# Kernel optimization log

Measured on AMD Instinct MI355X. Metric: run time of the kernel, lower is better.

The kernel has to match this reference:

```python
import math
import jax, jax.numpy as jnp
from jax import lax

D_MODEL = 2048
BATCH = 8
SEQ = 2048
DEPTH = 2

CTX_LEN = 256
GRID_W = 64
MLP_HIDDEN = 4 * D_MODEL
NORM_EPS = 1e-6
NEG_INF = -1e30
ROPE_BASE = 10000.0
N_EVEN = (DEPTH + 1) // 2
N_ODD = DEPTH // 2

NA_HEADS = 8
NA_HEAD_DIM = 128
NA_WIDTH = NA_HEADS * NA_HEAD_DIM
NA_WIN_ROWS = 8
NA_WIN_COLS = 16
NA_QCOLS = 16
NA_KCOLS = NA_QCOLS + NA_WIN_COLS

S5_WIDTH = D_MODEL // 2
S5_GROUP = 16
S5_GROUPS = S5_WIDTH // S5_GROUP
S5_STATE = 64
S5_DT_MIN = 1e-3
S5_DT_MAX = 1e-1

AB_IN = 3 * NA_WIDTH + S5_WIDTH
AB_OUT = NA_WIDTH + S5_WIDTH

GLA_HEADS = 4
GLA_DK = D_MODEL // 2 // GLA_HEADS
GLA_DV = D_MODEL // GLA_HEADS
GLA_QK = GLA_HEADS * GLA_DK
GLA_VW = GLA_HEADS * GLA_DV
GLA_RANK = 16
GLA_TAU = 16.0
GLA_CHUNK = 64
GLA_IN = 2 * GLA_QK + 2 * GLA_VW + 2 * GLA_RANK


def rmsnorm(x, g):
    xf = x.astype(jnp.float32)
    return xf * lax.rsqrt(jnp.mean(xf * xf, axis=-1, keepdims=True) + NORM_EPS) * g.astype(jnp.float32)


def modulate(h, shift, scale):
    return h * (1.0 + scale) + shift


def sq_relu_mlp(h, w1, w2):
    return jnp.square(jax.nn.relu(h @ w1)) @ w2


def rope_1d(x, pos):
    d = x.shape[-1]
    freqs = ROPE_BASE ** (-jnp.arange(0, d, 2, dtype=jnp.float32) / d)
    ang = pos[:, None] * freqs[None, :]
    cos = jnp.cos(ang)[None, :, None, :]
    sin = jnp.sin(ang)[None, :, None, :]
    x1, x2 = x[..., : d // 2], x[..., d // 2:]
    return jnp.concatenate([x1 * cos - x2 * sin, x1 * sin + x2 * cos], axis=-1)


def axial_rope(x, row_pos, col_pos):
    half = x.shape[-1] // 2
    return jnp.concatenate([rope_1d(x[..., :half], row_pos), rope_1d(x[..., half:], col_pos)], axis=-1)


def ctx_attention(q, k, v):
    s = jnp.einsum('bqhd,bkhd->bhqk', q, k) * q.shape[-1] ** -0.5
    return jnp.einsum('bhqk,bkhd->bqhd', jax.nn.softmax(s, axis=-1), v)


def neighbourhood_attention(q, k, v, kc, vc, rel_bias):
    B, S, H, dh = q.shape
    L = kc.shape[1]
    rows = S // GRID_W
    wh = min(NA_WIN_ROWS, rows)
    n_cb = GRID_W // NA_QCOLS
    scale = dh ** -0.5
    qg = q.reshape(B, rows, GRID_W, H, dh)
    kg = k.reshape(B, rows, GRID_W, H, dh)
    vg = v.reshape(B, rows, GRID_W, H, dh)

    def block(idx):
        r = idx // n_cb
        c0 = (idx % n_cb) * NA_QCOLS
        rs = jnp.clip(r - wh // 2, 0, rows - wh)
        ks0 = jnp.clip(c0 - NA_WIN_COLS // 2, 0, GRID_W - NA_KCOLS)
        qb = lax.dynamic_slice(qg, (0, r, c0, 0, 0), (B, 1, NA_QCOLS, H, dh))[:, 0]
        kb = lax.dynamic_slice(kg, (0, rs, ks0, 0, 0), (B, wh, NA_KCOLS, H, dh)).reshape(B, wh * NA_KCOLS, H, dh)
        vb = lax.dynamic_slice(vg, (0, rs, ks0, 0, 0), (B, wh, NA_KCOLS, H, dh)).reshape(B, wh * NA_KCOLS, H, dh)
        qcols = c0 + jnp.arange(NA_QCOLS)
        kcols = ks0 + jnp.arange(NA_KCOLS)
        krows = rs + jnp.arange(wh)
        win_start = jnp.clip(qcols - NA_WIN_COLS // 2, 0, GRID_W - NA_WIN_COLS)
        col_ok = (kcols[None, :] >= win_start[:, None]) & (kcols[None, :] < win_start[:, None] + NA_WIN_COLS)
        ri = krows - r + NA_WIN_ROWS - 1
        ci = jnp.clip(kcols[None, :] - qcols[:, None] + NA_WIN_COLS - 1, 0, 2 * NA_WIN_COLS - 2)
        bias = rel_bias[:, ri[:, None, None], ci[None, :, :]]
        bias = bias.transpose(0, 2, 1, 3).reshape(H, NA_QCOLS, wh * NA_KCOLS).astype(jnp.float32)
        mask = jnp.broadcast_to(col_ok[:, None, :], (NA_QCOLS, wh, NA_KCOLS)).reshape(NA_QCOLS, wh * NA_KCOLS)
        s_win = jnp.einsum('bqhd,bkhd->bhqk', qb, kb) * scale + bias
        s_win = jnp.where(mask, s_win, NEG_INF)
        s_ctx = jnp.einsum('bqhd,blhd->bhql', qb, kc) * scale
        p = jax.nn.softmax(jnp.concatenate([s_ctx, s_win], axis=-1), axis=-1)
        return (jnp.einsum('bhql,blhd->bqhd', p[..., :L], vc)
                + jnp.einsum('bhqk,bkhd->bqhd', p[..., L:], vb))

    out = lax.map(block, jnp.arange(rows * n_cb))
    out = out.reshape(rows, n_cb, B, NA_QCOLS, H, dh).transpose(2, 0, 1, 3, 4, 5)
    return out.reshape(B, S, H, dh)


def s5_discretize(lam_re, lam_im, log_dt, b_re, b_im):
    f32 = jnp.float32
    lam_re, lam_im = lam_re.astype(f32), lam_im.astype(f32)
    b_re, b_im = b_re.astype(f32), b_im.astype(f32)
    dt = jnp.exp(log_dt.astype(f32))[:, None]
    mag = jnp.exp(lam_re * dt)
    a_re = mag * jnp.cos(lam_im * dt)
    a_im = mag * jnp.sin(lam_im * dt)
    den = lam_re * lam_re + lam_im * lam_im
    f_re = ((a_re - 1.0) * lam_re + a_im * lam_im) / den
    f_im = (a_im * lam_re - (a_re - 1.0) * lam_im) / den
    bb_re = f_re[..., None] * b_re - f_im[..., None] * b_im
    bb_im = f_re[..., None] * b_im + f_im[..., None] * b_re
    return a_re, a_im, bb_re, bb_im


def _complex_linear_combine(e1, e2):
    a1r, a1i, b1r, b1i = e1
    a2r, a2i, b2r, b2i = e2
    return (a1r * a2r - a1i * a2i,
            a1r * a2i + a1i * a2r,
            a2r * b1r - a2i * b1i + b2r,
            a2r * b1i + a2i * b1r + b2i)


def s5_scan(u, lam_re, lam_im, log_dt, b_re, b_im, c_re, c_im, h0_re, h0_im, reverse):
    a_re, a_im, bb_re, bb_im = s5_discretize(lam_re, lam_im, log_dt, b_re, b_im)
    bu_re = jnp.einsum('btgc,gpc->btgp', u, bb_re)
    bu_im = jnp.einsum('btgc,gpc->btgp', u, bb_im)
    first = -1 if reverse else 0
    last = 0 if reverse else -1
    bu_re = bu_re.at[:, first].add(a_re * h0_re - a_im * h0_im)
    bu_im = bu_im.at[:, first].add(a_re * h0_im + a_im * h0_re)
    T = u.shape[1]
    ar = jnp.broadcast_to(a_re, (1, T) + a_re.shape)
    ai = jnp.broadcast_to(a_im, (1, T) + a_im.shape)
    _, _, h_re, h_im = lax.associative_scan(_complex_linear_combine, (ar, ai, bu_re, bu_im),
                                            reverse=reverse, axis=1)
    y = (jnp.einsum('btgp,gcp->btgc', h_re, c_re.astype(jnp.float32))
         - jnp.einsum('btgp,gcp->btgc', h_im, c_im.astype(jnp.float32)))
    return y, h_re[:, last], h_im[:, last]


def s5_bidirectional(ul, uc, lam_re, lam_im, log_dt, b_re, b_im, c_re, c_im, d_skip, glu_w, glu_b, ctx_out):
    B = ul.shape[0]
    grp = lambda u: u.reshape(u.shape[0], u.shape[1], S5_GROUPS, S5_GROUP).astype(jnp.float32)
    ul_g, uc_g = grp(ul), grp(uc)
    zero = jnp.zeros((B, S5_GROUPS, S5_STATE), jnp.float32)
    yl = 0.0
    yc = 0.0
    for dr, rev in enumerate((False, True)):
        prm = (lam_re[dr], lam_im[dr], log_dt[dr], b_re[dr], b_im[dr], c_re[dr], c_im[dr])
        ycd, hr, hi = s5_scan(uc_g, *prm, zero, zero, rev)
        yld, _, _ = s5_scan(ul_g, *prm, hr, hi, rev)
        yl = yl + yld
        yc = yc + ycd

    def finish(y, u):
        y = y.reshape(u.shape) + d_skip * u
        gl = jax.nn.gelu(y, approximate=False)
        return gl * jax.nn.sigmoid(gl @ glu_w + glu_b)

    return finish(yl, ul), (finish(yc, uc) if ctx_out else None)


def ab_mixer(hl, hc, w_in, w_out, rel_bias, lam_re, lam_im, log_dt, b_re, b_im, c_re, c_im,
             d_skip, glu_w, glu_b, ctx_out):
    B, S, _ = hl.shape
    L = hc.shape[1]
    cuts = [NA_WIDTH, 2 * NA_WIDTH, 3 * NA_WIDTH]
    ql, kl, vl, ul = jnp.split(hl @ w_in, cuts, axis=-1)
    qc, kc, vc, uc = jnp.split(hc @ w_in, cuts, axis=-1)
    heads = lambda z: z.reshape(z.shape[0], z.shape[1], NA_HEADS, NA_HEAD_DIM)
    kc_h, vc_h = heads(kc), heads(vc)
    na_l = neighbourhood_attention(heads(ql), heads(kl), heads(vl), kc_h, vc_h, rel_bias).reshape(B, S, NA_WIDTH)
    s5_l, s5_c = s5_bidirectional(ul, uc, lam_re, lam_im, log_dt, b_re, b_im, c_re, c_im,
                                  d_skip, glu_w, glu_b, ctx_out)
    yl = jnp.concatenate([na_l, s5_l], axis=-1) @ w_out
    if not ctx_out:
        return yl, None
    na_c = ctx_attention(heads(qc), kc_h, vc_h).reshape(B, L, NA_WIDTH)
    yc = jnp.concatenate([na_c, s5_c], axis=-1) @ w_out
    return yl, yc


def gla_chunked(q, k, v, log_a, s0):
    B, T, H, dk = q.shape
    dv = v.shape[-1]
    n = T // GLA_CHUNK
    q = q.reshape(B, n, GLA_CHUNK, H, dk)
    k = k.reshape(B, n, GLA_CHUNK, H, dk)
    v = v.reshape(B, n, GLA_CHUNK, H, dv)
    bc = jnp.cumsum(log_a.reshape(B, n, GLA_CHUNK, H, dk), axis=2)
    b_last = bc[:, :, -1:]
    q_in = q * jnp.exp(bc)
    k_in = k * jnp.exp(-bc)
    k_end = k * jnp.exp(b_last - bc)
    causal = jnp.tril(jnp.ones((GLA_CHUNK, GLA_CHUNK), dtype=bool))
    att = jnp.where(causal, jnp.einsum('bnihd,bnjhd->bnhij', q_in, k_in), 0.0)
    o_intra = jnp.einsum('bnhij,bnjhv->bnihv', att, v)
    decay = jnp.exp(b_last[:, :, 0])

    def step(state, xs):
        qi, ke, vv, dec = xs
        o = jnp.einsum('blhd,bhdv->blhv', qi, state)
        state = dec[..., None] * state + jnp.einsum('blhd,blhv->bhdv', ke, vv)
        return state, o

    xs = tuple(jnp.moveaxis(t, 1, 0) for t in (q_in, k_end, v, decay))
    s_fin, o_inter = lax.scan(step, s0, xs)
    o = o_intra + jnp.moveaxis(o_inter, 0, 1)
    return o.reshape(B, T, H, dv), s_fin


def gla_chunked_reverse(q, k, v, log_a, s0):
    o, s_fin = gla_chunked(jnp.flip(q, 1), jnp.flip(k, 1), jnp.flip(v, 1), jnp.flip(log_a, 1), s0)
    return jnp.flip(o, 1), s_fin


def gla_mixer(hl, hc, row_pos, col_pos, w_in, w_a2, b_a, norm_g, w_out, ctx_out):
    cuts = [GLA_QK, 2 * GLA_QK, 2 * GLA_QK + GLA_VW, 2 * GLA_QK + 2 * GLA_VW]

    def project(h):
        B, T, _ = h.shape
        q, k, v, g, a = jnp.split(h @ w_in, cuts, axis=-1)
        q = q.reshape(B, T, GLA_HEADS, GLA_DK).astype(jnp.float32) * GLA_DK ** -0.5
        k = k.reshape(B, T, GLA_HEADS, GLA_DK).astype(jnp.float32)
        v = v.reshape(B, T, GLA_HEADS, GLA_DV).astype(jnp.float32)
        g = g.reshape(B, T, GLA_HEADS, GLA_DV)
        log_a = [jax.nn.log_sigmoid((a[..., d * GLA_RANK:(d + 1) * GLA_RANK] @ w_a2[d] + b_a[d])
# ... rest of the reference not shown
```

## Files before the change

### kernel.hip

```cpp
#include <hip/hip_runtime.h>
#include <hip/hip_cooperative_groups.h>
#include <cstdio>
#include <cstdint>
namespace cg = cooperative_groups;
namespace pg8 {
#define PG8_LAS __attribute__((address_space(3)))
typedef unsigned short bf16_t;
typedef short bf16x8 __attribute__((ext_vector_type(8)));
typedef float f32x4 __attribute__((ext_vector_type(4)));
typedef unsigned u32x4 __attribute__((ext_vector_type(4)));
constexpr int BM = 256, BK = 64, HALF = 128, HTB = HALF * BK * 2  , STAGE_BYTES = 8 * HTB, NXCD = 8, WGM = 8;

__host__ __device__ __forceinline__ int lds_byte(int r, int c) { const int st = (r >> 4) * 2 + (c >> 5), rr = r & 15, cc = c & 31, ob = rr * 64 + cc * 2; return st * 1024 + (ob ^ (((ob >> 9) & 1) << 5)); }
__host__ __device__ __forceinline__ void stage_rc(int b, int& R, int& C) { const int st = b / 1024, sb = b % 1024, swz = sb ^ (((sb >> 9) & 1) << 5); R = (st >> 1) * 16 + swz / 64; C = (st & 1) * 32 + (swz % 64) / 2; }
__host__ __device__ __forceinline__ int perm32(int rho) { const int n = rho >> 4, i = rho & 15; return 8 * (i >> 2) + 4 * n + (i & 3); }

struct Unit { int pm, pn, ks; };
struct Gemm { const bf16_t* A; const bf16_t* Bt; int M, N, K, KL; };

struct StaticOrder {
    int nM, nN, nwg, G, c;
    __host__ __device__ void init(int M, int N, int G_, int c_) { nM = M / BM; nN = N / BM; nwg = nM * nN; G = G_; c = c_; }
    __host__ __device__ bool next(int i, Unit& u) const {
        const long L = (long)i * G + c; if (L >= nwg) return false;
// ... 193 lines not shown
        int colt = u.pn * 256; const int t = colt / split_cols; colt -= t * split_cols;
        bf16_t* base = t == 0 ? O0 : (t == 1 ? O1 : (t == 2 ? O2 : O3)); const int ld = t == 3 ? ld3 : ld0;
        const int row0 = u.pm * 256 + wr * 64 + fr, col0 = colt + wc * 32 + 8 * fq;
#pragma unroll
        for (int ai = 0; ai < 2; ++ai)
#pragma unroll
            for (int m = 0; m < 4; ++m) { bf16_t* rowp = base + (size_t)(row0 + ai * 128 + m * 16) * ld + col0;
#pragma unroll
                for (int bj = 0; bj < 2; ++bj) { f32x4 v0 = acc[ai][bj][m][0], v1 = acc[ai][bj][m][1];
                    if (act) {
#pragma unroll
                        for (int e = 0; e < 4; ++e) { float a = fmaxf(v0[e], 0.f), b = fmaxf(v1[e], 0.f); v0[e] = a * a; v1[e] = b * b; } }
                    u32x4 w; w.x = pk_bf16(v0[0], v0[1]); w.y = pk_bf16(v0[2], v0[3]); w.z = pk_bf16(v1[0], v1[1]); w.w = pk_bf16(v1[2], v1[3]);
                    *(u32x4*)(rowp + bj * 128) = w; } }
    }
};
struct EpiGlu {
    static constexpr bool PERM = true, AFTER_DRAIN = false;
    const bf16_t* GL; const float* bias; bf16_t* MIX;
    __device__ __forceinline__ void operator()(const f32x4 (&acc)[2][2][4][2], const pg8::Unit& u, int wr, int wc, int fr, int fq) const {
        const int row0 = u.pm * 256 + wr * 64 + fr, col0 = u.pn * 256 + wc * 32 + 8 * fq;
#pragma unroll
        for (int bj = 0; bj < 2; ++bj) { const int col = col0 + bj * 128;
            const f32x4 b0 = *(const f32x4*)(bias + col), b1 = *(const f32x4*)(bias + col + 4);
#pragma unroll
            for (int ai = 0; ai < 2; ++ai)
#pragma unroll
                for (int m = 0; m < 4; ++m) { const size_t row = (size_t)(row0 + ai * 128 + m * 16);
                    const u32x4 g = *(const u32x4*)(GL + row * 1024 + col);
                    const f32x4 v0 = acc[ai][bj][m][0] + b0, v1 = acc[ai][bj][m][1] + b1;
                    float gl[8] = {bf_lo(g.x), bf_hi(g.x), bf_lo(g.y), bf_hi(g.y), bf_lo(g.z), bf_hi(g.z), bf_lo(g.w), bf_hi(g.w)};
                    float o[8];
#pragma unroll
                    for (int e = 0; e < 4; ++e) { o[e] = gl[e] * __builtin_amdgcn_rcpf(1.f + __expf(-v0[e])); o[4 + e] = gl[4 + e] * __builtin_amdgcn_rcpf(1.f + __expf(-v1[e])); }
                    u32x4 w; w.x = pk_bf16(o[0], o[1]); w.y = pk_bf16(o[2], o[3]); w.z = pk_bf16(o[4], o[5]); w.w = pk_bf16(o[6], o[7]);
                    *(u32x4*)(MIX + row * 2048 + 1024 + col) = w; } }
    }
};
struct EpiResid {
    static constexpr bool PERM = true, AFTER_DRAIN = false;
    const float *inL, *inC; float *outL, *outC; const float* gate;
    __device__ __forceinline__ void operator()(const f32x4 (&acc)[2][2][4][2], const pg8::Unit& u, int wr, int wc, int fr, int fq) const {
        const int r0 = u.pm * 256; const bool lat = r0 < ML;
        const char* in = (const char*)(lat ? inL + (size_t)r0 * DM : inC + (size_t)(r0 - ML) * DM);
        char* out = (char*)(lat ? outL + (size_t)r0 * DM : outC + (size_t)(r0 - ML) * DM);
        const char* gp = (const char*)(gate + (size_t)(lat ? (r0 >> 11) : 8) * 12288);
        const unsigned colb = (unsigned)(u.pn * 256 + wc * 32 + 8 * fq) * 4u;
        const unsigned rowb = (unsigned)(wr * 64 + fr) * (unsigned)(DM * 4) + colb;
#pragma unroll
        for (int bj = 0; bj < 2; ++bj) {
            const f32x4 g0 = *(const f32x4*)(gp + colb + bj * 512), g1 = *(const f32x4*)(gp + colb + bj * 512 + 16);
#pragma unroll
            for (int ai = 0; ai < 2; ++ai)
#pragma unroll
                for (int m = 0; m < 4; ++m) { const unsigned off = rowb + (unsigned)((ai * 128 + m * 16) * DM * 4 + bj * 512);
                    const f32x4 x0 = *(const f32x4*)(in + off), x1 = *(const f32x4*)(in + off + 16);
                    *(f32x4*)(out + off) = x0 + g0 * acc[ai][bj][m][0];
                    *(f32x4*)(out + off + 16) = x1 + g1 * acc[ai][bj][m][1]; } }
    }
};

struct EpiPart {
    static constexpr bool PERM = true, AFTER_DRAIN = false;
    float* P;
    __device__ __forceinline__ void operator()(const f32x4 (&acc)[2][2][4][2], const pg8::Unit& u, int wr, int wc, int fr, int fq) const {
        char* out = (char*)(P + ((size_t)u.ks * MC + (size_t)(u.pm * 256 - ML)) * DM);
        const unsigned colb = (unsigned)(u.pn * 256 + wc * 32 + 8 * fq) * 4u;
// ... 159 lines not shown
    const int fr = lane & 15, fq = lane >> 4;
    const int pg = dir * 64 + g;
    const float* LR = p.in[14] + pg * 64; const float* LI = p.in[15] + pg * 64;
    const float dt = expf(p.in[16][pg]);
    const float* BR = p.in[17] + (size_t)pg * 1024; const float* BI = p.in[18] + (size_t)pg * 1024;
    const float* CR = p.in[19] + (size_t)pg * 1024; const float* CI = p.in[20] + (size_t)pg * 1024;
    float ar, ai; { float t0, t1; s5_disc(LR[lane], LI[lane], dt, ar, ai, t0, t1); }
    bf16x8 bbA[8];
#pragma unroll
    for (int q = 0; q < 8; ++q) {
        const int sg = q * 16 + fr, pp = sg >> 1, part = sg & 1;
        float a_r, a_i, f_r, f_i; s5_disc(LR[pp], LI[pp], dt, a_r, a_i, f_r, f_i);
        u32x4 w = {0u, 0u, 0u, 0u};
        if (fq < 2) {
            const f32x4 br0 = *(const f32x4*)(BR + pp * 16 + fq * 8), br1 = *(const f32x4*)(BR + pp * 16 + fq * 8 + 4);
            const f32x4 bi0 = *(const f32x4*)(BI + pp * 16 + fq * 8), bi1 = *(const f32x4*)(BI + pp * 16 + fq * 8 + 4);
            f32x4 v0, v1;
            if (part == 0) { v0 = br0 * f_r - bi0 * f_i; v1 = br1 * f_r - bi1 * f_i; } else { v0 = bi0 * f_r + br0 * f_i; v1 = bi1 * f_r + br1 * f_i; }
            w.x = pk_bf16(v0[0], v0[1]); w.y = pk_bf16(v0[2], v0[3]); w.z = pk_bf16(v1[0], v1[1]); w.w = pk_bf16(v1[2], v1[3]);
        }
        bbA[q] = __builtin_bit_cast(bf16x8, w);
    }
    bf16x8 cA[4];
#pragma unroll
    for (int kk = 0; kk < 4; ++kk) { const int p0 = kk * 16 + fq * 4;
        const f32x4 cr = *(const f32x4*)(CR + fr * 64 + p0), ci = *(const f32x4*)(CI + fr * 64 + p0);
        u32x4 w; w.x = pk_bf16(cr[0], -ci[0]); w.y = pk_bf16(cr[1], -ci[1]); w.z = pk_bf16(cr[2], -ci[2]); w.w = pk_bf16(cr[3], -ci[3]);
        cA[kk] = __builtin_bit_cast(bf16x8, w); }
    LAS float* BU = (LAS float*)wl;
    LAS unsigned* HH = (LAS unsigned*)(wl + 16 * 132 * 4);
    const bf16_t* P0 = (const bf16_t*)(p.ws + WS_PROJ0);
    bf16_t* YS = (bf16_t*)(p.ws + WS_YS5) + (size_t)dir * MT * 1024;
    float hr = 0.f, hi = 0.f;
    const float a2r = ar * ar - ai * ai, a2i = 2.f * ar * ai;
    const f32x4 z4 = {0.f, 0.f, 0.f, 0.f};
    auto rowof = [&](int ti_) { const int s = ti_ * 16 + fr;
        return dir == 0 ? (s < 256 ? ML + b * 256 + s : b * 2048 + (s - 256)) : (s < 256 ? ML + b * 256 + 255 - s : b * 2048 + 2047 - (s - 256)); };
    int row_n = rowof(0);
    u32x4 uw_n = {0u, 0u, 0u, 0u};
    if (fq < 2) uw_n = *(const u32x4*)(P0 + (size_t)row_n * P0LD + 3072 + g * 16 + fq * 8);
    for (int ti = 0; ti < 144; ++ti) {
        const int row = row_n; const bf16x8 ub = __builtin_bit_cast(bf16x8, uw_n);
        if (ti + 1 < 144) { row_n = rowof(ti + 1); if (fq < 2) uw_n = *(const u32x4*)(P0 + (size_t)row_n * P0LD + 3072 + g * 16 + fq * 8); }
#pragma unroll
        for (int q = 0; q < 8; ++q) { const f32x4 d = MFMA16(bbA[q], ub, z4); *(LAS f32x4*)(BU + fr * 132 + q * 16 + fq * 4) = d; }
        WAVE_LDS_SYNC();
        f32x2 bu[16];
#pragma unroll
        for (int t = 0; t < 16; ++t) bu[t] = *(const LAS f32x2*)(BU + t * 132 + 2 * lane);
        float hre[16], him[16];
        hre[0] = ar * hr - ai * hi + bu[0].x; him[0] = ar * hi + ai * hr + bu[0].y;
        hre[1] = ar * hre[0] - ai * him[0] + bu[1].x; him[1] = ar * him[0] + ai * hre[0] + bu[1].y;
#pragma unroll
        for (int t = 2; t < 16; ++t) { const float cx = ar * bu[t - 1].x - ai * bu[t - 1].y + bu[t].x, cy = ar * bu[t - 1].y + ai * bu[t - 1].x + bu[t].y;
            hre[t] = a2r * hre[t - 2] - a2i * him[t - 2] + cx; him[t] = a2r * him[t - 2] + a2i * hre[t - 2] + cy; }
        hr = hre[15]; hi = him[15];
#pragma unroll
        for (int t = 0; t < 16; ++t) HH[t * 68 + lane] = pk_bf16(hre[t], him[t]);
        WAVE_LDS_SYNC();
        f32x4 y = z4;
#pragma unroll
        for (int kk = 0; kk < 4; ++kk) { const bf16x8 hb = *(const LAS bf16x8*)(HH + fr * 68 + kk * 16 + fq * 4); y = MFMA16(cA[kk], hb, y); }
        u32x2 o; o.x = pk_bf16(y[0], y[1]); o.y = pk_bf16(y[2], y[3]);
        *(u32x2*)(YS + (size_t)row * 1024 + g * 16 + fq * 4) = o;
        WAVE_LDS_SYNC();
    }
}

__device__ __forceinline__ void na_item(const Params& p, int item, int lane, const LAS float* RBL) {
    const bf16_t* P0 = (const bf16_t*)(p.ws + WS_PROJ0); const bf16_t* VT = (const bf16_t*)(p.ws + WS_VT0); bf16_t* MIX = (bf16_t*)(p.ws + WS_MIX);
    const int fr = lane & 15, fq = lane >> 4;
    int b, h, c0 = 0, ks0 = 0, nwin = 0, rsA = 0, rsB = 0, rA = 0, rB = 0, qrowA, qrowB;
    if (item < 4096) { b = item >> 9; const int rem = item & 511; h = rem >> 6; const int pr = rem & 63; rA = (pr >> 2) * 2; rB = rA + 1; c0 = (pr & 3) * 16;
        rsA = min(max(rA - 4, 0), 24); rsB = min(max(rB - 4, 0), 24); nwin = rsB - rsA + 8; ks0 = min(max(c0 - 8, 0), 32);
        qrowA = b * 2048 + rA * 64 + c0 + fr; qrowB = qrowA + 64; }
    else { const int it = item - 4096; b = it >> 6; h = (it >> 3) & 7; qrowA = ML + b * 256 + (it & 7) * 32 + fr; qrowB = qrowA + 16; }
    const int nblkk = 8 + nwin;
    bf16x8 qfA[4], qfB[4];
#pragma unroll
    for (int kk = 0; kk < 4; ++kk) { qfA[kk] = *(const bf16x8*)(P0 + (size_t)qrowA * P0LD + h * 128 + kk * 32 + fq * 8); qfB[kk] = *(const bf16x8*)(P0 + (size_t)qrowB * P0LD + h * 128 + kk * 32 + fq * 8); }
    float mA = -1e30f, lA = 0.f, mB = -1e30f, lB = 0.f;
    f32x4 oA[8], oB[8];
    const f32x4 z4 = {0.f, 0.f, 0.f, 0.f};
#pragma unroll
    for (int dt = 0; dt < 8; ++dt) { oA[dt] = z4; oB[dt] = z4; }
    const int qcol = c0 + fr, wst = min(max(qcol - 8, 0), 48);
    auto krow_of = [&](int blk_) { return blk_ < 8 ? ML + b * 256 + blk_ * 32 : b * 2048 + (rsA + blk_ - 8) * 64 + ks0; };
    const int kperm = (fr >> 2) * 8 + (fr & 3);
    bf16x8 kc0[4], kc1[4];
    { const bf16_t* kp0 = P0 + (size_t)(krow_of(0) + kperm) * P0LD + 1024 + h * 128 + fq * 8;
#pragma unroll
// ... 25 lines not shown
#pragma unroll
            for (int e = 0; e < 8; ++e) { const int kcol = ks0 + fq * 8 + e; const bool ok = kcol >= wst && kcol < wst + 16;
                sA[e] = (ok && actA) ? sA[e] + bvA[e] : -1e30f; sB[e] = (ok && actB) ? sB[e] + bvB[e] : -1e30f; } }
        float bmA = sA[0], bmB = sB[0];
#pragma unroll
        for (int e = 1; e < 8; ++e) { bmA = fmaxf(bmA, sA[e]); bmB = fmaxf(bmB, sB[e]); }
        bmA = fmaxf(bmA, __shfl_xor(bmA, 16)); bmA = fmaxf(bmA, __shfl_xor(bmA, 32)); bmB = fmaxf(bmB, __shfl_xor(bmB, 16)); bmB = fmaxf(bmB, __shfl_xor(bmB, 32));
        const float mnA = fmaxf(mA, bmA), alA = __expf(mA - mnA), mnB = fmaxf(mB, bmB), alB = __expf(mB - mnB);
        float psA = 0.f, psB = 0.f;
#pragma unroll
        for (int e = 0; e < 8; ++e) { sA[e] = __expf(sA[e] - mnA); psA += sA[e]; sB[e] = __expf(sB[e] - mnB); psB += sB[e]; }
        psA += __shfl_xor(psA, 16); psA += __shfl_xor(psA, 32); psB += __shfl_xor(psB, 16); psB += __shfl_xor(psB, 32);
        lA = lA * alA + psA; mA = mnA; lB = lB * alB + psB; mB = mnB;
        u32x4 pwA, pwB;
        pwA.x = pk_bf16(sA[0], sA[1]); pwA.y = pk_bf16(sA[2], sA[3]); pwA.z = pk_bf16(sA[4], sA[5]); pwA.w = pk_bf16(sA[6], sA[7]);
        pwB.x = pk_bf16(sB[0], sB[1]); pwB.y = pk_bf16(sB[2], sB[3]); pwB.z = pk_bf16(sB[4], sB[5]); pwB.w = pk_bf16(sB[6], sB[7]);
        const bf16x8 pfA = __builtin_bit_cast(bf16x8, pwA), pfB = __builtin_bit_cast(bf16x8, pwB);
#pragma unroll
        for (int dt = 0; dt < 8; ++dt) { const bf16x8 vf = __builtin_bit_cast(bf16x8, vv[dt]);
            oA[dt] = oA[dt] * alA; oA[dt] = MFMA16(vf, pfA, oA[dt]); oB[dt] = oB[dt] * alB; oB[dt] = MFMA16(vf, pfB, oB[dt]); }
#pragma unroll
        for (int kk = 0; kk < 4; ++kk) { kc0[kk] = kn0[kk]; kc1[kk] = kn1[kk]; }
    }
    const float invA = 1.f / lA, invB = 1.f / lB;
    bf16_t* opA = MIX + (size_t)qrowA * 2048 + h * 128 + fq * 4; bf16_t* opB = MIX + (size_t)qrowB * 2048 + h * 128 + fq * 4;
#pragma unroll
    for (int dt = 0; dt < 8; ++dt) { u32x2 o; o.x = pk_bf16(oA[dt][0] * invA, oA[dt][1] * invA); o.y = pk_bf16(oA[dt][2] * invA, oA[dt][3] * invA); *(u32x2*)(opA + dt * 16) = o;
        u32x2 o2; o2.x = pk_bf16(oB[dt][0] * invB, oB[dt][1] * invB); o2.y = pk_bf16(oB[dt][2] * invB, oB[dt][3] * invB); *(u32x2*)(opB + dt * 16) = o2; }
}

__device__ __forceinline__ void xpose_wave_tile(const float* __restrict__ src, bf16_t* __restrict__ dst, int K, int N, int kt, int ntile, LAS unsigned* l32, int lane) {
    const int k0 = kt * 64, n0 = ntile * 64; const bool ok = (n0 + lane) < N;
    const float* sp = src + (size_t)k0 * N + n0 + lane;
    { float v[64];
#pragma unroll
        for (int i = 0; i < 64; ++i) v[i] = ok ? sp[(size_t)i * N] : 0.f;
#pragma unroll
        for (int i = 0; i < 32; ++i) l32[lane * 33 + i] = pk_bf16(v[2 * i], v[2 * i + 1]); }
    WAVE_LDS_SYNC();
#pragma unroll
    for (int j = 0; j < 8; ++j) { const int c = j * 64 + lane, row = c >> 3, chn = c & 7;
        u32x4 w; w.x = l32[row * 33 + chn * 4]; w.y = l32[row * 33 + chn * 4 + 1]; w.z = l32[row * 33 + chn * 4 + 2]; w.w = l32[row * 33 + chn * 4 + 3];
        *(u32x4*)(dst + (size_t)(n0 + row) * K + k0 + chn * 8) = w; }
    WAVE_LDS_SYNC();
}
__device__ __forceinline__ void xpose_item(const Params& p, int tile, LAS unsigned* l32, int lane) {
    const float* src; bf16_t* dst; int K, N, nkt;
    if (tile < 1024) { src = p.in[12]; dst = (bf16_t*)(p.ws + WS_WABOUT); K = 2048; N = 2048; nkt = 32; }
    else if (tile < 1280) { tile -= 1024; src = p.in[22]; dst = (bf16_t*)(p.ws + WS_WGLU); K = 1024; N = 1024; nkt = 16; }
    else if (tile < 5376) { tile -= 1280; src = p.in[8]; dst = (bf16_t*)(p.ws + WS_W1); K = 2048; N = 8192; nkt = 32; }
    else if (tile < 9472) { tile -= 5376; src = p.in[8] + (size_t)2048 * 8192; dst = (bf16_t*)(p.ws + WS_W1) + (size_t)8192 * 2048; K = 2048; N = 8192; nkt = 32; }
    else if (tile < 13568) { tile -= 9472; src = p.in[9]; dst = (bf16_t*)(p.ws + WS_W2); K = 8192; N = 2048; nkt = 128; }
    else if (tile < 17664) { tile -= 13568; src = p.in[9] + (size_t)8192 * 2048; dst = (bf16_t*)(p.ws + WS_W2) + (size_t)2048 * 8192; K = 8192; N = 2048; nkt = 128; }
    else if (tile < 20864) { tile -= 17664; src = p.in[24]; dst = (bf16_t*)(p.ws + WS_WGIN); K = 2048; N = 6176; nkt = 32; }
    else { tile -= 20864; src = p.in[28]; dst = (bf16_t*)(p.ws + WS_WGOUT); K = 2048; N = 2048; nkt = 32; }
    xpose_wave_tile(src, dst, K, N, tile % nkt, tile / nkt, l32, lane);
}

__device__ __forceinline__ void phase_mix0(const Params& p, LAS unsigned char* lds, int tid, int bid, int nblk) {
    const int wid = tid >> 6, lane = tid & 63;
    LAS float* RBL = (LAS float*)(lds + 51200);
    LAS unsigned* XL32 = (LAS unsigned*)(lds + 66560 + wid * 8448);
    for (int i = tid; i < 8 * 15 * 31; i += 512) RBL[i] = p.in[13][i];
    __syncthreads();
    if (wid < 4) { for (int sw = bid * 4 + wid; sw < 1024; sw += nblk * 4) s5_wave(p, sw, lds + wid * 12800, lane); }
    unsigned* ctr = (unsigned*)p.ws + 16;
    for (;;) { unsigned it = 0; if (lane == 0) it = atomicAdd(ctr, 1u); it = __builtin_amdgcn_readfirstlane(it); if (it >= 4608u + 2736u) break;
        if (it < 5472u) { if (it & 1u) { const int t0 = (int)(it >> 1) * 8; for (int j = 0; j < 8; ++j) xpose_item(p, t0 + j, XL32, lane); } else na_item(p, (int)(it >> 1), lane, RBL); }
        else na_item(p, (int)(it - 2736u), lane, RBL); }
}

// ... 86 lines not shown
                float c0 = cr0, s0 = sr0, c1 = cr1, s1 = sr1;
                if (halfsel) { s0 = sc0; c0 = cc0; s1 = sc1; c1 = cc1; }
                if (lowpart) { q0 = q0 * c0 - q2a * s0; k0 = k0 * c0 - k2a * s0; q1 = q1 * c1 - q2b * s1; k1 = k1 * c1 - k2b * s1; }
                else { q0 = q0 * c0 + q2a * s0; k0 = k0 * c0 + k2a * s0; q1 = q1 * c1 + q2b * s1; k1 = k1 * c1 + k2b * s1; } }
            const float e0 = __expf(bc0), e1 = __expf(bc1), ie0 = __builtin_amdgcn_rcpf(e0), ie1 = __builtin_amdgcn_rcpf(e1);
            const float ki0 = k0 * ie0, ki1 = k1 * ie1;
            *(unsigned*)(qo + (size_t)t * 1024) = pk_bf16(q0 * e0, q1 * e1);
            *(unsigned*)(ko + (size_t)t * 1024) = pk_bf16(ki0, ki1);
            const unsigned kew = pk_bf16(ki0 * eb0, ki1 * eb1);
            kela[tt] = (bf16_t)(kew & 0xffffu); kelb[tt] = (bf16_t)(kew >> 16);
            { const float nc0 = cc0 * cd0 - sc0 * sd0, ns0 = sc0 * cd0 + cc0 * sd0, nc1 = cc1 * cd1 - sc1 * sd1, ns1 = sc1 * cd1 + cc1 * sd1; cc0 = nc0; sc0 = ns0; cc1 = nc1; sc1 = ns1; }
        }
        __syncthreads();
        {
            const int wv_ = tid >> 6, ln_ = tid & 63;
#pragma unroll
            for (int j = 0; j < 8; ++j) { const int row = wv_ * 64 + j * 8 + (ln_ >> 3), chn = ln_ & 7; const LAS unsigned* kr = (const LAS unsigned*)(KE + row * 66) + chn * 4;
                bf16_t* keo = KENDT + ((size_t)(((row >> 8) * 288 + cid) * 4 + h) * 256 + (row & 255)) * 64 + chn * 8;
                u32x4 o; o.x = kr[0]; o.y = kr[1]; o.z = kr[2]; o.w = kr[3]; *(u32x4*)keo = o; } }
    }
}

__device__ __forceinline__ void phase_glascan(const Params& p, LAS unsigned char* lds, int tid, int bid, int nblk) {
    const bf16_t* QIN = (const bf16_t*)(p.ws + WS_QIN); const bf16_t* KIN = (const bf16_t*)(p.ws + WS_KIN); const bf16_t* KENDT = (const bf16_t*)(p.ws + WS_KENDT);
    const bf16_t* VT1 = (const bf16_t*)(p.ws + WS_VT1); const float* DEC = (const float*)(p.ws + WS_DEC);
    const int wid = tid >> 6, lane = tid & 63, fr = lane & 15, fq = lane >> 4;
    LAS unsigned char* QL = lds;
    LAS unsigned char* KL = lds + 33792;
    LAS unsigned char* EL = lds + 67584;
    LAS unsigned char* AL = lds + 104448;
    LAS float* DL = (LAS float*)(lds + 113664);
    const f32x4 z4 = {0.f, 0.f, 0.f, 0.f};
    for (int item = bid; item < 256; item += nblk) {
        const int xg = item & 7, ig = item >> 3, grp = (ig >> 2) * 8 + xg;
        const int seq = grp >> 1, dir = grp & 1, dvs = ig & 3, b = seq >> 2, h = seq & 3;
        const int dv0 = dvs * 128 + wid * 16;
        bf16_t* OFB = (bf16_t*)(p.ws + (dir ? WS_V1 : WS_QK));
        f32x4 S[16];
#pragma unroll
        for (int kt = 0; kt < 16; ++kt) S[kt] = z4;
        auto cid_of = [&](int n_) { const bool lt = n_ >= 4; return dir == 0 ? (lt ? b * 32 + (n_ - 4) : 256 + b * 4 + n_) : (lt ? b * 32 + 31 - (n_ - 4) : 256 + b * 4 + 3 - n_); };
        u32x4 rq[4], rk[4], re[4]; float rd = 0.f; bf16x8 rv[2];
        auto fetch = [&](int n_) { const int cid_ = cid_of(n_); const int row0_ = cid_ * 64; const size_t cb_ = (size_t)((dir * 288 + cid_) * 4 + h);
            if (n_ >= 4) {
#pragma unroll
                for (int i = 0; i < 4; ++i) { const int piece = tid + i * 512, r = piece >> 5, c16 = piece & 31;
                    const size_t go = ((size_t)dir * MT + row0_ + r) * 1024 + h * 256 + c16 * 8;
                    rq[i] = *(const u32x4*)(QIN + go); rk[i] = *(const u32x4*)(KIN + go); } }
#pragma unroll
            for (int i = 0; i < 4; ++i) { const int piece = tid + i * 512, r = piece >> 3, c16 = piece & 7;
                re[i] = *(const u32x4*)(KENDT + (cb_ * 256 + r) * 64 + c16 * 8); }
            if (tid < 256) rd = DEC[cb_ * 256 + tid];
#pragma unroll
            for (int ts = 0; ts < 2; ++ts) rv[ts] = *(const bf16x8*)(VT1 + ((size_t)(cid_ * 4 + h) * 512 + dv0 + fr) * 64 + ts * 32 + fq * 8); };
        fetch(0);
        for (int n = 0; n < 36; ++n) {
            const bool lat = n >= 4;
            const int cid = cid_of(n);
            const int row0 = cid * 64;
            __syncthreads();
            if (lat) {
#pragma unroll
                for (int i = 0; i < 4; ++i) { const int piece = tid + i * 512, r = piece >> 5, c16 = piece & 31;
                    *(LAS u32x4*)(QL + r * 528 + c16 * 16) = rq[i]; *(LAS u32x4*)(KL + r * 528 + c16 * 16) = rk[i]; }
            }
#pragma unroll
            for (int i = 0; i < 4; ++i) { const int piece = tid + i * 512, r = piece >> 3, c16 = piece & 7; *(LAS u32x4*)(EL + r * 144 + c16 * 16) = re[i]; }
            if (tid < 256) DL[tid] = rd;
// ... 13 lines not shown
                        const int ti = tit * 16 + fr;
#pragma unroll
                        for (int e = 0; e < 4; ++e) { const int tj = jt * 16 + fq * 4 + e; const bool keep = dir == 0 ? (tj <= ti) : (tj >= ti); a[e] = keep ? a[e] : 0.f; }
                    }
                    u32x2 w; w.x = pk_bf16(a[0], a[1]); w.y = pk_bf16(a[2], a[3]);
                    *(LAS u32x2*)(AL + (tit * 16 + fr) * 144 + (jt * 16 + fq * 4) * 2) = w; }
                f32x4 O[4] = {z4, z4, z4, z4};
#pragma unroll
                for (int kp = 0; kp < 8; ++kp) { u32x4 sw; sw.x = pk_bf16(S[2 * kp][0], S[2 * kp][1]); sw.y = pk_bf16(S[2 * kp][2], S[2 * kp][3]); sw.z = pk_bf16(S[2 * kp + 1][0], S[2 * kp + 1][1]); sw.w = pk_bf16(S[2 * kp + 1][2], S[2 * kp + 1][3]);
                    const bf16x8 sA = __builtin_bit_cast(bf16x8, sw);
#pragma unroll
                    for (int tt = 0; tt < 4; ++tt) { const u32x2 lo = *(const LAS u32x2*)(QL + (tt * 16 + fr) * 528 + (kp * 32 + fq * 4) * 2), hi = *(const LAS u32x2*)(QL + (tt * 16 + fr) * 528 + (kp * 32 + 16 + fq * 4) * 2);
                        u32x4 qw; qw.x = lo.x; qw.y = lo.y; qw.z = hi.x; qw.w = hi.y;
                        O[tt] = MFMA16(sA, __builtin_bit_cast(bf16x8, qw), O[tt]); } }
                __syncthreads();
#pragma unroll
                for (int tt = 0; tt < 4; ++tt) {
#pragma unroll
                    for (int ts = 0; ts < 2; ++ts) { const bf16x8 ab = *(const LAS bf16x8*)(AL + (tt * 16 + fr) * 144 + (ts * 32 + fq * 8) * 2); O[tt] = MFMA16(vf[ts], ab, O[tt]); }
                    u32x2 o; o.x = pk_bf16(O[tt][0], O[tt][1]); o.y = pk_bf16(O[tt][2], O[tt][3]);
                    *(u32x2*)(OFB + (size_t)(row0 + tt * 16 + fr) * 2048 + h * 512 + dv0 + fq * 4) = o; }
            }
#pragma unroll
            for (int kt = 0; kt < 16; ++kt) { const f32x4 d4 = *(const LAS f32x4*)(DL + kt * 16 + fq * 4); S[kt] = S[kt] * d4;
#pragma unroll
                for (int ts = 0; ts < 2; ++ts) { const bf16x8 kf = *(const LAS bf16x8*)(EL + (kt * 16 + fr) * 144 + (ts * 32 + fq * 8) * 2); S[kt] = MFMA16(kf, vf[ts], S[kt]); } }
        }
    }
}

__device__ __forceinline__ void phase_glafin(const Params& p, int gw, int nw, int lane) {
    const bf16_t* OF = (const bf16_t*)(p.ws + WS_QK); const bf16_t* OB = (const bf16_t*)(p.ws + WS_V1); const bf16_t* G1 = (const bf16_t*)(p.ws + WS_G1);
    bf16_t* MIX = (bf16_t*)(p.ws + WS_MIX); const float* NG = p.in[27];
    for (int it = gw; it < ML * 4; it += nw) { const int row = it >> 2, h = it & 3; const size_t off = (size_t)row * 2048 + h * 512 + lane * 8;
        const u32x4 a = *(const u32x4*)(OF + off), bb = *(const u32x4*)(OB + off), g = *(const u32x4*)(G1 + off);
        float o[8] = {bf_lo(a.x) + bf_lo(bb.x), bf_hi(a.x) + bf_hi(bb.x), bf_lo(a.y) + bf_lo(bb.y), bf_hi(a.y) + bf_hi(bb.y), bf_lo(a.z) + bf_lo(bb.z), bf_hi(a.z) + bf_hi(bb.z), bf_lo(a.w) + bf_lo(bb.w), bf_hi(a.w) + bf_hi(bb.w)};
        float gg[8] = {bf_lo(g.x), bf_hi(g.x), bf_lo(g.y), bf_hi(g.y), bf_lo(g.z), bf_hi(g.z), bf_lo(g.w), bf_hi(g.w)};
        float ss = 0.f;
#pragma unroll
        for (int e = 0; e < 8; ++e) ss += o[e] * o[e];
        ss = wave_sum(ss);
        const float rstd = rsqrtf(ss * (1.f / 512.f) + 1e-6f);
        const f32x4 n0 = *(const f32x4*)(NG + lane * 8), n1 = *(const f32x4*)(NG + lane * 8 + 4);
        float r[8];
#pragma unroll
        for (int e = 0; e < 8; ++e) { const float ng = e < 4 ? n0[e & 3] : n1[e & 3]; r[e] = o[e] * rstd * ng * (gg[e] / (1.f + __expf(-gg[e]))); }
        u32x4 w; w.x = pk_bf16(r[0], r[1]); w.y = pk_bf16(r[2], r[3]); w.z = pk_bf16(r[4], r[5]); w.w = pk_bf16(r[6], r[7]);
        *(u32x4*)(MIX + off) = w; }
}


#define XB_TMO      128
#define XB_XCNT(j)  (256  + 64 * (j))
#define XB_XSUB(j)  (1280 + 64 * (j))
#define XB_XGEN(j)  (2304 + 64 * (j))
#define XB_TOP      3328
#define XB_TOPGEN   3392
#define XCD_BAR_WORDS 3456
#define XB_SPIN_CAP (1u << 18)

__device__ __forceinline__ unsigned xb_ld(unsigned* p)              { return __hip_atomic_load(p, __ATOMIC_RELAXED, __HIP_MEMORY_SCOPE_AGENT); }
__device__ __forceinline__ unsigned xb_add(unsigned* p, unsigned v) { return __hip_atomic_fetch_add(p, v, __ATOMIC_RELAXED, __HIP_MEMORY_SCOPE_AGENT); }
__device__ __forceinline__ unsigned xb_xcc_id() { return (unsigned)__builtin_amdgcn_s_getreg((3 << 11) | 20) & 0xFu; }
#define XB_SPIN(cond, bar) do { unsigned _sp = 0; while (cond) { __builtin_amdgcn_s_sleep(1); \
    if ((++_sp & 255u) == 0u) { if (xb_ld(&(bar)[XB_TMO])) break; if (_sp > XB_SPIN_CAP) { atomicAdd(&(bar)[XB_TMO], 1u); break; } } } } while (0)

struct XcdBarrier {
    unsigned* bar; unsigned x;
    volatile LAS unsigned* st;
};

__device__ __forceinline__ XcdBarrier xcd_barrier_post(unsigned* bar, volatile LAS unsigned* st) {
    XcdBarrier b; b.bar = bar; b.x = xb_xcc_id(); b.st = st;
    if (threadIdx.x == 0) (void)xb_add(&bar[XB_XCNT(b.x)], 1u);
    return b;
}
__device__ __forceinline__ void xcd_barrier_complete(unsigned* bar, unsigned x, unsigned& nloc, unsigned& nx) {
    const unsigned G = gridDim.x * gridDim.y * gridDim.z;
    unsigned sum, cnt, mine, sp = 0u;
    for (;;) {
        sum = 0u; cnt = 0u; mine = 0u;
// ... 20 lines not shown
            __builtin_amdgcn_fence(__ATOMIC_RELEASE, "agent");
            asm volatile("s_waitcnt vmcnt(0)" ::: "memory");
            const unsigned og = xb_add(&bar[XB_TOP], 1u);
            const unsigned tg = og / nx;
            if (og + 1u == (tg + 1u) * nx) xb_add(&bar[XB_TOPGEN], 1u);
            else XB_SPIN(xb_ld(&bar[XB_TOPGEN]) == tg, bar);
            __builtin_amdgcn_fence(__ATOMIC_ACQUIRE, "agent");
            xb_add(&bar[XB_XGEN(b.x)], 1u);
            asm volatile("s_waitcnt vmcnt(0)" ::: "memory");
        } else {
            XB_SPIN(xb_ld(&bar[XB_XGEN(b.x)]) == gen, bar);
            __builtin_amdgcn_fence(__ATOMIC_ACQUIRE, "agent");
            asm volatile("s_waitcnt vmcnt(0)" ::: "memory");
        }
    }
    __syncthreads();
}

__global__ void __launch_bounds__(512, 2) fwd_mega(Params p) {
    extern __shared__ __attribute__((aligned(16))) unsigned char smem[];
    LAS unsigned char* lds = (LAS unsigned char*)smem;
    cg::grid_group grid = cg::this_grid();
    const int tid = threadIdx.x, bid = blockIdx.x, nblk = gridDim.x, wid = tid >> 6, lane = tid & 63;
    const int gw = bid * 8 + wid, nw = nblk * 8;
    unsigned char* ws = p.ws;
    float* mod = (float*)(ws + WS_MOD);
    float* XL = p.out; float* XC = (float*)(ws + WS_XC);
    bf16_t* H = (bf16_t*)(ws + WS_H); bf16_t* MIX = (bf16_t*)(ws + WS_MIX);
#define RUN(k) (p.ph_lo <= (k) && (k) < p.ph_hi)
#define SYNC(k) do { if (p.ph_lo <= (k) && (k) + 1 < p.ph_hi) xcd_barrier(xbar); } while (0)
#define GEMM_BF16(k, Aop, Bop, Mv, Nv, Kv, EB) do { if (RUN(k)) { const pg8::Gemm g{(Aop), (Bop), (Mv), (Nv), (Kv), 0}; pg8::StaticOrder S; S.init(g.M, g.N, nblk, bid); __syncthreads(); \
        pg8::gemm_phase<EpiBf16S, pg8::StaticOrder, true, true>(lds, g, S, (EB)); } SYNC(k); } while (0)
#define GEMM_RES(k, Aop, Bop, Mv, Nv, Kv, ER) do { if (RUN(k)) { const pg8::Gemm g{(Aop), (Bop), (Mv), (Nv), (Kv), 0}; pg8::StaticOrder S; S.init(g.M, g.N, nblk, bid); __syncthreads(); \
        pg8::gemm_phase<EpiResid, pg8::StaticOrder, false, true>(lds, g, S, (ER)); } SYNC(k); } while (0)
    volatile LAS unsigned* xst = (volatile LAS unsigned*)(lds + LDS_BYTES - 16);
    if (tid == 0) { xst[0] = 0u; xst[1] = 0u; }
    __syncthreads();
    XcdBarrier xbar = xcd_barrier_post((unsigned*)(ws + 4096), xst);
    if (p.ph_lo < 0) grid.sync();
    if (RUN(0)) phase_prep(p, lds, tid, bid, nblk);
    SYNC(0);
    if (RUN(1)) phase_norm(p.in[0], p.in[2], p.in[6], mod, 0, 2048, H, MT, gw, nw, lane);
    SYNC(1);
    GEMM_BF16(2, H, (const bf16_t*)(ws + WS_WABIN), MT, 4096, 2048, (EpiBf16S{(bf16_t*)(ws + WS_PROJ0), nullptr, nullptr, nullptr, P0LD, 0, 1 << 30, 0}));
    if (RUN(3)) phase_vt0(p, tid, bid, nblk);
    SYNC(3);
    if (RUN(4)) phase_mix0(p, lds, tid, bid, nblk);
    SYNC(4);
    if (RUN(5)) phase_s5fin(p, bid * 512 + tid, nblk * 512);
    SYNC(5);
    if (RUN(6)) { const pg8::Gemm g{(const bf16_t*)(ws + WS_GL), (const bf16_t*)(ws + WS_WGLU), MT, 1024, 1024, 0}; pg8::StaticOrder S; S.init(g.M, g.N, nblk, bid); __syncthreads();
        EpiGlu eg{(const bf16_t*)(ws + WS_GL), p.in[23], MIX}; pg8::gemm_phase<EpiGlu, pg8::StaticOrder, true, true>(lds, g, S, eg); }
    SYNC(6);
    GEMM_RES(7, MIX, (const bf16_t*)(ws + WS_WABOUT), MT, 2048, 2048, (EpiResid{p.in[0], p.in[2], XL, XC, mod + 4096}));
    if (RUN(8)) phase_norm(XL, XC, p.in[7], mod, 6144, 8192, H, MT, gw, nw, lane);
    SYNC(8);
    GEMM_BF16(9, H, (const bf16_t*)(ws + WS_W1), MT, 8192, 2048, (EpiBf16S{(bf16_t*)(ws + WS_HID), nullptr, nullptr, nullptr, 8192, 0, 1 << 30, 1}));
    if (RUN(10)) { { const pg8::Gemm g{(const bf16_t*)(ws + WS_HID), (const bf16_t*)(ws + WS_W2), ML, 2048, 8192, 0}; pg8::StaticOrder S; S.init(g.M, g.N, nblk, bid); __syncthreads();
          pg8::gemm_phase<EpiResid, pg8::StaticOrder, false, true>(lds, g, S, (EpiResid{XL, XC, XL, XC, mod + 10240})); }
        { const pg8::Gemm g{(const bf16_t*)(ws + WS_HID), (const bf16_t*)(ws + WS_W2), MT, 2048, 8192, 2048}; SplitOrder S{nblk, bid}; __syncthreads();
          pg8::gemm_phase<EpiPart, SplitOrder, true, true>(lds, g, S, (EpiPart{(float*)(ws + WS_PART)})); } }
    SYNC(10);
    if (RUN(11)) phase_norm(XL, XC, p.in[6] + 2048, mod + 9 * 12288, 0, 2048, H, MT, gw, nw, lane, (const float*)(ws + WS_PART), mod + 8 * 12288 + 10240);
    SYNC(11);
    if (RUN(12)) { const pg8::Gemm g{H, (const bf16_t*)(ws + WS_WGIN), MT, 6400, 2048, 0}; Proj1Order S; S.init(nblk, bid); __syncthreads();
        pg8::gemm_phase<EpiBf16S, Proj1Order, true, true>(lds, g, S, (EpiBf16S{(bf16_t*)(ws + WS_QK), (bf16_t*)(ws + WS_V1), (bf16_t*)(ws + WS_G1), (bf16_t*)(ws + WS_A1), 2048, 256, 2048, 0})); }
    SYNC(12);
    if (RUN(13)) phase_glaprep(p, lds, tid, bid, nblk);
    SYNC(13);
    if (RUN(14)) phase_glascan(p, lds, tid, bid, nblk);
    SYNC(14);
    if (RUN(15)) phase_glafin(p, gw, nw, lane);
    SYNC(15);
    GEMM_RES(16, MIX, (const bf16_t*)(ws + WS_WGOUT), ML, 2048, 2048, (EpiResid{XL, XC, XL, XC, mod + 9 * 12288 + 4096}));
    if (RUN(17)) phase_norm(XL, XC, p.in[7] + 2048, mod + 9 * 12288, 6144, 8192, H, ML, gw, nw, lane);
    SYNC(17);
    GEMM_BF16(18, H, (const bf16_t*)(ws + WS_W1) + (size_t)8192 * 2048, ML, 8192, 2048, (EpiBf16S{(bf16_t*)(ws + WS_HID), nullptr, nullptr, nullptr, 8192, 0, 1 << 30, 1}));
    GEMM_RES(19, (const bf16_t*)(ws + WS_HID), (const bf16_t*)(ws + WS_W2) + (size_t)2048 * 8192, ML, 2048, 8192, (EpiResid{XL, XC, XL, XC, mod + 9 * 12288 + 10240}));
    if (RUN(20)) phase_final_norm(XL, p.in[10], gw, nw, lane);
}

extern "C" void kernel_launch(void* const* d_in, const int* in_sizes, int n_in, void* d_out, int out_size, void* d_ws, size_t ws_size, hipStream_t stream) {
    static int grid = 0;
    if (grid == 0) {
        if (n_in != 29 || ws_size < WS_END) { fprintf(stderr, "kernel_launch: need 29 inputs and %zu bytes of workspace; got %d, %zu\n", (size_t)WS_END, n_in, ws_size); grid = -1; return; }
        int dev = 0, cus = 0, per_cu = 0;
        hipGetDevice(&dev); hipDeviceGetAttribute(&cus, hipDeviceAttributeMultiprocessorCount, dev);
        if (hipFuncSetAttribute((const void*)fwd_mega, hipFuncAttributeMaxDynamicSharedMemorySize, LDS_BYTES) != hipSuccess) { fprintf(stderr, "kernel_launch: hipFuncSetAttribute failed\n"); grid = -1; return; }
        hipOccupancyMaxActiveBlocksPerMultiprocessor(&per_cu, (const void*)fwd_mega, 512, LDS_BYTES);
        if (per_cu < 1) per_cu = 1;
        (void)hipGetLastError();
        grid = cus * per_cu;
// ... 17 lines not shown
```

Baseline: 4.243 ms.

## Tweak S5 scan, GLA scan ordering, glafin prefetch, and GEMM template flags

Bundles several unrelated changes. The S5 recurrence goes from a two-step unrolled form back to a sequential complex recurrence, the GLU epilogue uses true division instead of rcp, and the weight transpose loads in two halves to cut register pressure. It also simplifies the GLA scan work-item mapping, prefetches the next item's loads in the GLA finalize loop, flips a GEMM template flag for the residual epilogues, and changes when the initial grid sync runs. The scan and division changes lengthen dependency chains or add cost, while the prefetch and register reduction aim to hide latency.

```diff
diff --git a/kernel.hip b/kernel.hip
--- a/kernel.hip
+++ b/kernel.hip
@@ -249,7 +249,7 @@
                     float gl[8] = {bf_lo(g.x), bf_hi(g.x), bf_lo(g.y), bf_hi(g.y), bf_lo(g.z), bf_hi(g.z), bf_lo(g.w), bf_hi(g.w)};
                     float o[8];
 #pragma unroll
-                    for (int e = 0; e < 4; ++e) { o[e] = gl[e] * __builtin_amdgcn_rcpf(1.f + __expf(-v0[e])); o[4 + e] = gl[4 + e] * __builtin_amdgcn_rcpf(1.f + __expf(-v1[e])); }
+                    for (int e = 0; e < 4; ++e) { o[e] = gl[e] / (1.f + __expf(-v0[e])); o[4 + e] = gl[4 + e] / (1.f + __expf(-v1[e])); }
                     u32x4 w; w.x = pk_bf16(o[0], o[1]); w.y = pk_bf16(o[2], o[3]); w.z = pk_bf16(o[4], o[5]); w.w = pk_bf16(o[6], o[7]);
                     *(u32x4*)(MIX + row * 2048 + 1024 + col) = w; } }
     }
@@ -475,7 +475,6 @@
     const bf16_t* P0 = (const bf16_t*)(p.ws + WS_PROJ0);
     bf16_t* YS = (bf16_t*)(p.ws + WS_YS5) + (size_t)dir * MT * 1024;
     float hr = 0.f, hi = 0.f;
-    const float a2r = ar * ar - ai * ai, a2i = 2.f * ar * ai;
     const f32x4 z4 = {0.f, 0.f, 0.f, 0.f};
     auto rowof = [&](int ti_) { const int s = ti_ * 16 + fr;
         return dir == 0 ? (s < 256 ? ML + b * 256 + s : b * 2048 + (s - 256)) : (s < 256 ? ML + b * 256 + 255 - s : b * 2048 + 2047 - (s - 256)); };
@@ -491,15 +490,10 @@
         f32x2 bu[16];
 #pragma unroll
         for (int t = 0; t < 16; ++t) bu[t] = *(const LAS f32x2*)(BU + t * 132 + 2 * lane);
-        float hre[16], him[16];
-        hre[0] = ar * hr - ai * hi + bu[0].x; him[0] = ar * hi + ai * hr + bu[0].y;
-        hre[1] = ar * hre[0] - ai * him[0] + bu[1].x; him[1] = ar * him[0] + ai * hre[0] + bu[1].y;
-#pragma unroll
-        for (int t = 2; t < 16; ++t) { const float cx = ar * bu[t - 1].x - ai * bu[t - 1].y + bu[t].x, cy = ar * bu[t - 1].y + ai * bu[t - 1].x + bu[t].y;
-            hre[t] = a2r * hre[t - 2] - a2i * him[t - 2] + cx; him[t] = a2r * him[t - 2] + a2i * hre[t - 2] + cy; }
-        hr = hre[15]; hi = him[15];
-#pragma unroll
-        for (int t = 0; t < 16; ++t) HH[t * 68 + lane] = pk_bf16(hre[t], him[t]);
+#pragma unroll
+        for (int t = 0; t < 16; ++t) {
+            const float nr = ar * hr - ai * hi + bu[t].x, ni = ar * hi + ai * hr + bu[t].y; hr = nr; hi = ni;
+            HH[t * 68 + lane] = pk_bf16(hr, hi); }
         WAVE_LDS_SYNC();
         f32x4 y = z4;
 #pragma unroll
@@ -591,11 +585,12 @@
 __device__ __forceinline__ void xpose_wave_tile(const float* __restrict__ src, bf16_t* __restrict__ dst, int K, int N, int kt, int ntile, LAS unsigned* l32, int lane) {
     const int k0 = kt * 64, n0 = ntile * 64; const bool ok = (n0 + lane) < N;
     const float* sp = src + (size_t)k0 * N + n0 + lane;
-    { float v[64];
-#pragma unroll
-        for (int i = 0; i < 64; ++i) v[i] = ok ? sp[(size_t)i * N] : 0.f;
-#pragma unroll
-        for (int i = 0; i < 32; ++i) l32[lane * 33 + i] = pk_bf16(v[2 * i], v[2 * i + 1]); }
+#pragma unroll
+    for (int hh = 0; hh < 2; ++hh) { float v[32];
+#pragma unroll
+        for (int i = 0; i < 32; ++i) v[i] = ok ? sp[(size_t)(hh * 32 + i) * N] : 0.f;
+#pragma unroll
+        for (int i = 0; i < 16; ++i) l32[lane * 33 + hh * 16 + i] = pk_bf16(v[2 * i], v[2 * i + 1]); }
     WAVE_LDS_SYNC();
 #pragma unroll
     for (int j = 0; j < 8; ++j) { const int c = j * 64 + lane, row = c >> 3, chn = c & 7;
@@ -748,8 +743,7 @@
     LAS float* DL = (LAS float*)(lds + 113664);
     const f32x4 z4 = {0.f, 0.f, 0.f, 0.f};
     for (int item = bid; item < 256; item += nblk) {
-        const int xg = item & 7, ig = item >> 3, grp = (ig >> 2) * 8 + xg;
-        const int seq = grp >> 1, dir = grp & 1, dvs = ig & 3, b = seq >> 2, h = seq & 3;
+        const int seq = item >> 3, dir = (item >> 2) & 1, dvs = item & 3, b = seq >> 2, h = seq & 3;
         const int dv0 = dvs * 128 + wid * 16;
         bf16_t* OFB = (bf16_t*)(p.ws + (dir ? WS_V1 : WS_QK));
         f32x4 S[16];
@@ -829,8 +823,12 @@
 __device__ __forceinline__ void phase_glafin(const Params& p, int gw, int nw, int lane) {
     const bf16_t* OF = (const bf16_t*)(p.ws + WS_QK); const bf16_t* OB = (const bf16_t*)(p.ws + WS_V1); const bf16_t* G1 = (const bf16_t*)(p.ws + WS_G1);
     bf16_t* MIX = (bf16_t*)(p.ws + WS_MIX); const float* NG = p.in[27];
-    for (int it = gw; it < ML * 4; it += nw) { const int row = it >> 2, h = it & 3; const size_t off = (size_t)row * 2048 + h * 512 + lane * 8;
-        const u32x4 a = *(const u32x4*)(OF + off), bb = *(const u32x4*)(OB + off), g = *(const u32x4*)(G1 + off);
+    auto offof = [&](int it_) { return (size_t)(it_ >> 2) * 2048 + (it_ & 3) * 512 + lane * 8; };
+    u32x4 a = {0u, 0u, 0u, 0u}, bb = a, g = a; size_t off = 0;
+    if (gw < ML * 4) { off = offof(gw); a = *(const u32x4*)(OF + off); bb = *(const u32x4*)(OB + off); g = *(const u32x4*)(G1 + off); }
+    for (int it = gw; it < ML * 4; it += nw) {
+        u32x4 an = a, bn = bb, gn = g; size_t offn = off;
+        if (it + nw < ML * 4) { offn = offof(it + nw); an = *(const u32x4*)(OF + offn); bn = *(const u32x4*)(OB + offn); gn = *(const u32x4*)(G1 + offn); }
         float o[8] = {bf_lo(a.x) + bf_lo(bb.x), bf_hi(a.x) + bf_hi(bb.x), bf_lo(a.y) + bf_lo(bb.y), bf_hi(a.y) + bf_hi(bb.y), bf_lo(a.z) + bf_lo(bb.z), bf_hi(a.z) + bf_hi(bb.z), bf_lo(a.w) + bf_lo(bb.w), bf_hi(a.w) + bf_hi(bb.w)};
         float gg[8] = {bf_lo(g.x), bf_hi(g.x), bf_lo(g.y), bf_hi(g.y), bf_lo(g.z), bf_hi(g.z), bf_lo(g.w), bf_hi(g.w)};
         float ss = 0.f;
@@ -843,7 +841,8 @@
 #pragma unroll
         for (int e = 0; e < 8; ++e) { const float ng = e < 4 ? n0[e & 3] : n1[e & 3]; r[e] = o[e] * rstd * ng * (gg[e] / (1.f + __expf(-gg[e]))); }
         u32x4 w; w.x = pk_bf16(r[0], r[1]); w.y = pk_bf16(r[2], r[3]); w.z = pk_bf16(r[4], r[5]); w.w = pk_bf16(r[6], r[7]);
-        *(u32x4*)(MIX + off) = w; }
+        *(u32x4*)(MIX + off) = w;
+        a = an; bb = bn; g = gn; off = offn; }
 }
 
 
@@ -930,12 +929,12 @@
 #define GEMM_BF16(k, Aop, Bop, Mv, Nv, Kv, EB) do { if (RUN(k)) { const pg8::Gemm g{(Aop), (Bop), (Mv), (Nv), (Kv), 0}; pg8::StaticOrder S; S.init(g.M, g.N, nblk, bid); __syncthreads(); \
         pg8::gemm_phase<EpiBf16S, pg8::StaticOrder, true, true>(lds, g, S, (EB)); } SYNC(k); } while (0)
 #define GEMM_RES(k, Aop, Bop, Mv, Nv, Kv, ER) do { if (RUN(k)) { const pg8::Gemm g{(Aop), (Bop), (Mv), (Nv), (Kv), 0}; pg8::StaticOrder S; S.init(g.M, g.N, nblk, bid); __syncthreads(); \
-        pg8::gemm_phase<EpiResid, pg8::StaticOrder, false, true>(lds, g, S, (ER)); } SYNC(k); } while (0)
+        pg8::gemm_phase<EpiResid, pg8::StaticOrder, true, true>(lds, g, S, (ER)); } SYNC(k); } while (0)
     volatile LAS unsigned* xst = (volatile LAS unsigned*)(lds + LDS_BYTES - 16);
     if (tid == 0) { xst[0] = 0u; xst[1] = 0u; }
     __syncthreads();
     XcdBarrier xbar = xcd_barrier_post((unsigned*)(ws + 4096), xst);
-    if (p.ph_lo < 0) grid.sync();
+    if (p.ph_hi - p.ph_lo > 1) grid.sync();
     if (RUN(0)) phase_prep(p, lds, tid, bid, nblk);
     SYNC(0);
     if (RUN(1)) phase_norm(p.in[0], p.in[2], p.in[6], mod, 0, 2048, H, MT, gw, nw, lane);
@@ -955,7 +954,7 @@
     SYNC(8);
     GEMM_BF16(9, H, (const bf16_t*)(ws + WS_W1), MT, 8192, 2048, (EpiBf16S{(bf16_t*)(ws + WS_HID), nullptr, nullptr, nullptr, 8192, 0, 1 << 30, 1}));
     if (RUN(10)) { { const pg8::Gemm g{(const bf16_t*)(ws + WS_HID), (const bf16_t*)(ws + WS_W2), ML, 2048, 8192, 0}; pg8::StaticOrder S; S.init(g.M, g.N, nblk, bid); __syncthreads();
-          pg8::gemm_phase<EpiResid, pg8::StaticOrder, false, true>(lds, g, S, (EpiResid{XL, XC, XL, XC, mod + 10240})); }
+          pg8::gemm_phase<EpiResid, pg8::StaticOrder, true, true>(lds, g, S, (EpiResid{XL, XC, XL, XC, mod + 10240})); }
         { const pg8::Gemm g{(const bf16_t*)(ws + WS_HID), (const bf16_t*)(ws + WS_W2), MT, 2048, 8192, 2048}; SplitOrder S{nblk, bid}; __syncthreads();
           pg8::gemm_phase<EpiPart, SplitOrder, true, true>(lds, g, S, (EpiPart{(float*)(ws + WS_PART)})); } }
     SYNC(10);
```

New measurement: 4.220 ms. Within noise of the previous version (-0.5%).
